# Kernel optimization log

Hardware: AMD Instinct MI355X
Metric: run time of the kernel (lower is better)

The kernel has to match this reference:

```python
import jax
import jax.numpy as jnp
from jax import lax
import numpy as np

D_MODEL = 1024
BATCH = 2
SEQ = 8192
DEPTH = 4

HEAD_DIM = 64
GROUP_HEADS = 4
GROUP_WIDTH = GROUP_HEADS * HEAD_DIM
D_MIX = 4 * GROUP_WIDTH
GLA_RANK = 16
GLA_TAU = 16.0
GLA_CHUNK = 64
GRID_W = 64
NA_ROWS_MAX = 8
NA_COLS = 16
LRU_CONV = 4
LRU_CONV_LEFT = 2
LRU_C = 8.0
DIL_PAIRS = ((128, 1), (512, 4), (2048, 16))
ROPE_THETA = 10000.0
D_FF = -(-8 * D_MODEL // (3 * 256)) * 256
EPS = 1e-6
SPLITS = (GROUP_WIDTH,) * 4 + (2 * GLA_RANK,) + (GROUP_WIDTH,) * 3 + (GROUP_WIDTH,) * 2 + (GROUP_WIDTH,) * 3
D_IN = sum(SPLITS)


def rmsnorm(x, g):
    xf = x.astype(jnp.float32)
    y = xf * lax.rsqrt(jnp.mean(xf * xf, axis=-1, keepdims=True) + EPS)
    return (y * g.astype(jnp.float32)).astype(x.dtype)


def to_heads(t):
    B, L, _ = t.shape
    return t.reshape(B, L, -1, HEAD_DIM).transpose(0, 2, 1, 3)


def from_heads(t):
    B, H, L, dh = t.shape
    return t.transpose(0, 2, 1, 3).reshape(B, L, H * dh)


def rope(t, cos, sin):
    t1, t2 = jnp.split(t, 2, axis=-1)
    c = cos.astype(t.dtype)
    s = sin.astype(t.dtype)
    return jnp.concatenate([t1 * c - t2 * s, t2 * c + t1 * s], axis=-1)


def gla_chunked(q, k, v, log_a):
    B, H, L, dk = q.shape
    dv = v.shape[-1]
    C = GLA_CHUNK
    n = L // C
    q, k, v, log_a = [t.reshape(B, H, n, C, -1) for t in (q, k, v, log_a)]
    b = jnp.cumsum(log_a, axis=3)
    b_last = b[:, :, :, C - 1:C, :]
    b_mid = b[:, :, :, C // 2 - 1:C // 2, :]
    att = jnp.einsum('bhnck,bhnsk->bhncs', q * jnp.exp(b - b_mid), k * jnp.exp(b_mid - b))
    tri = np.tril(np.ones((C, C), dtype=bool))
    att = jnp.where(tri, att, 0.0)
    o_intra = jnp.einsum('bhncs,bhnsv->bhncv', att, v)
    chunk_kv = jnp.einsum('bhnck,bhncv->bhnkv', k * jnp.exp(b_last - b), v)
    decay = jnp.exp(b_last[:, :, :, 0, :])

    def step(S, inp):
        kv_c, d_c = inp
        return S * d_c[..., None] + kv_c, S

    S0 = jnp.zeros((B, H, dk, dv), jnp.float32)
    _, S_prev = lax.scan(step, S0, (jnp.moveaxis(chunk_kv, 2, 0), jnp.moveaxis(decay, 2, 0)))
    S_prev = jnp.moveaxis(S_prev, 0, 2)
    o_inter = jnp.einsum('bhnck,bhnkv->bhncv', q * jnp.exp(b), S_prev)
    return (o_intra + o_inter).reshape(B, H, L, dv)


def gla_mixer(q, k, v, g, z, w_gate, b_gate, norm_g):
    B, L, _ = q.shape
    f32 = jnp.float32
    zl = z.astype(f32).reshape(B, L, 2, GLA_RANK)
    logit = jnp.einsum('bler,erc->eblc', zl, w_gate.astype(f32)) + b_gate.astype(f32)[:, None, None, :]
    log_a = jax.nn.log_sigmoid(logit) / GLA_TAU
    qh = to_heads(q).astype(f32) * (HEAD_DIM ** -0.5)
    kh = to_heads(k).astype(f32)
    vh = to_heads(v).astype(f32)
    flip = lambda t: jnp.flip(t, axis=2)
    o_f = gla_chunked(qh, kh, vh, to_heads(log_a[0]))
    o_b = flip(gla_chunked(flip(qh), flip(kh), flip(vh), flip(to_heads(log_a[1]))))
    o = o_f + o_b
    o = o * lax.rsqrt(jnp.mean(o * o, axis=-1, keepdims=True) + EPS)
    o = o * norm_g.astype(f32).reshape(GROUP_HEADS, 1, HEAD_DIM)
    return (from_heads(o) * jax.nn.silu(g.astype(f32))).astype(q.dtype)


def neighbourhood_attention(q, k, v, rpb):
    B, H, L, dh = q.shape
    rows = L // GRID_W
    kr = min(NA_ROWS_MAX, rows)
    grid = lambda t: t.reshape(B, H, rows, GRID_W, dh)
    qg, kg, vg = grid(q), grid(k), grid(v)
    r = np.arange(rows)
    row_idx = np.clip(r - kr // 2, 0, rows - kr)[:, None] + np.arange(kr)[None, :]
    k_rows = kg[:, :, row_idx]
    v_rows = vg[:, :, row_idx]
    c = np.arange(GRID_W)
    col_start = np.clip(c - NA_COLS // 2, 0, GRID_W - NA_COLS)
    col_ok = (c[None, :] >= col_start[:, None]) & (c[None, :] < col_start[:, None] + NA_COLS)
    dr = row_idx - r[:, None]
    dc = np.clip(c[None, :] - c[:, None], -(NA_COLS - 1), NA_COLS - 1)
    bias = rpb[:, (dr + NA_ROWS_MAX - 1)[:, None, :, None], (dc + NA_COLS - 1)[None, :, None, :]]
    s = jnp.einsum('bhrqd,bhrikd->bhrqik', qg, k_rows).astype(jnp.float32) * (dh ** -0.5)
    s = s + bias.astype(jnp.float32)
    s = jnp.where(col_ok[:, None, :], s, -jnp.inf)
    p = jax.nn.softmax(s.reshape(B, H, rows, GRID_W, kr * GRID_W), axis=-1).reshape(s.shape)
    o = jnp.einsum('bhrqik,bhrikd->bhrqd', p.astype(v.dtype), v_rows)
    return o.reshape(B, H, L, dh)


def linear_scan(a, u):
    def combine(left, right):
        a_l, u_l = left
        a_r, u_r = right
        return a_l * a_r, a_r * u_l + u_r
    return lax.associative_scan(combine, (a, u), axis=1)[1]


def rglru_mixer(xb, gate, conv_w, conv_b, w_a, b_a, w_x, b_x, lam):
    B, L, C = xb.shape
    f32 = jnp.float32
    xp = jnp.pad(xb.astype(f32), ((0, 0), (LRU_CONV_LEFT, LRU_CONV - 1 - LRU_CONV_LEFT), (0, 0)))
    xc = conv_b.astype(f32)
    for j in range(LRU_CONV):
        xc = xc + xp[:, j:j + L, :] * conv_w[j].astype(f32)
    xh = xc.reshape(B, L, GROUP_HEADS, HEAD_DIM)
    r = jax.nn.sigmoid(jnp.einsum('blhi,ehij->eblhj', xh, w_a.astype(f32)).reshape(2, B, L, C)
                       + b_a.astype(f32)[:, None, None, :])
    i = jax.nn.sigmoid(jnp.einsum('blhi,ehij->eblhj', xh, w_x.astype(f32)).reshape(2, B, L, C)
                       + b_x.astype(f32)[:, None, None, :])
    log_a = -LRU_C * r * jax.nn.softplus(-lam.astype(f32))[:, None, None, :]
    a = jnp.exp(log_a)
    u = jnp.sqrt(-jnp.expm1(2.0 * log_a)) * (i * xc[None])
    flip = lambda t: jnp.flip(t, axis=1)
    h = linear_scan(a[0], u[0]) + flip(linear_scan(flip(a[1]), flip(u[1])))
    return (h * jax.nn.gelu(gate.astype(f32))).astype(xb.dtype)


def band_attention(q, k, v, radius):
    lead = q.shape[:-2]
    n, dh = q.shape[-2], q.shape[-1]
    Q = radius
    nb = -(-n // Q)
    n_pad = nb * Q
    nl = len(lead)
    qb = jnp.pad(q, ((0, 0),) * nl + ((0, n_pad - n), (0, 0))).reshape(lead + (nb, Q, dh))
    padkv = lambda t: jnp.pad(t, ((0, 0),) * nl + ((Q, n_pad - n + Q), (0, 0))).reshape(lead + (nb + 2, Q, dh))
    kp, vp = padkv(k), padkv(v)
    band = lambda t: jnp.concatenate([t[..., 0:nb, :, :], t[..., 1:nb + 1, :, :], t[..., 2:nb + 2, :, :]], axis=-2)
    kb, vb = band(kp), band(vp)
    blk = np.arange(nb)[:, None, None]
    qpos = blk * Q + np.arange(Q)[None, :, None]
    kpos = blk * Q + np.arange(3 * Q)[None, None, :] - Q
    valid = (np.abs(kpos - qpos) <= radius) & (kpos >= 0) & (kpos < n)
    s = jnp.einsum('...bqd,...bkd->...bqk', qb, kb).astype(jnp.float32) * (dh ** -0.5)
    s = jnp.where(valid, s, -jnp.inf)
    m = jnp.max(s, axis=-1, keepdims=True)
    e = jnp.exp(s - m)
    den = jnp.sum(e, axis=-1, keepdims=True)
    o = jnp.einsum('...bqk,...bkd->...bqd', (e / den).astype(v.dtype), vb)
    lse = (m + jnp.log(den))[..., 0]
    o = o.reshape(lead + (n_pad, dh))[..., :n, :]
    lse = lse.reshape(lead + (n_pad,))[..., :n]
    return o, lse


def dilated_attention(q, k, v):
    B, H, L, dh = q.shape
    outs, lses = [], []
    for window, dil in DIL_PAIRS:
        radius = window // (2 * dil)
        n = L // dil
        sub = lambda t: t.reshape(B, H, n, dil, dh).transpose(0, 1, 3, 2, 4)
        o, lse = band_attention(sub(q), sub(k), sub(v), radius)
        outs.append(o.transpose(0, 1, 3, 2, 4).reshape(B, H, L, dh).astype(jnp.float32))
        lses.append(lse.transpose(0, 1, 3, 2).reshape(B, H, L))
    wts = jax.nn.softmax(jnp.stack(lses, axis=0), axis=0)
    return jnp.einsum('gbhl,gbhld->bhld', wts, jnp.stack(outs, axis=0)).astype(q.dtype)


def setup_inputs(seed: int = 0) -> dict:
    key = jax.random.key(seed)
    ks = jax.random.split(key, 24)
    f32 = jnp.float32
    nrm = lambda k, shape, scale: scale * jax.random.normal(k, shape, f32)
    gain = lambda k, d: 1.0 + 0.02 * jax.random.normal(k, (DEPTH, d), f32)
    u = jax.random.uniform(ks[14], (DEPTH, 2, GROUP_WIDTH), f32, 0.9, 0.999)
    return {
        "x": jax.random.normal(ks[0], (BATCH, SEQ, D_MODEL), f32),
        "mix_norm_pre": gain(ks[1], D_MODEL),
        "mix_norm_post": gain(ks[2], D_MODEL),
        "w_in": nrm(ks[3], (DEPTH, D_MODEL, D_IN), D_MODEL ** -0.5),
        "gla_w_gate": nrm(ks[4], (DEPTH, 2, GLA_RANK, GROUP_WIDTH), GLA_RANK ** -0.5),
        "gla_b_gate": nrm(ks[5], (DEPTH, 2, GROUP_WIDTH), 0.1),
        "gla_norm": gain(ks[6], GROUP_WIDTH),
        "na_rpb": nrm(ks[7], (DEPTH, GROUP_HEADS, 2 * NA_ROWS_MAX - 1, 2 * NA_COLS - 1), 0.1),
        "lru_conv_w": nrm(ks[8], (DEPTH, LRU_CONV, GROUP_WIDTH), LRU_CONV ** -0.5),
        "lru_conv_b": nrm(ks[9], (DEPTH, GROUP_WIDTH), 0.02),
        "lru_w_a": nrm(ks[10], (DEPTH, 2, GROUP_HEADS, HEAD_DIM, HEAD_DIM), HEAD_DIM ** -0.5),
        "lru_b_a": nrm(ks[11], (DEPTH, 2, GROUP_WIDTH), 0.1),
        "lru_w_x": nrm(ks[12], (DEPTH, 2, GROUP_HEADS, HEAD_DIM, HEAD_DIM), HEAD_DIM ** -0.5),
        "lru_b_x": nrm(ks[13], (DEPTH, 2, GROUP_WIDTH), 0.1),
        "lru_lambda": jnp.log(u) - jnp.log1p(-u),
        "w_out": nrm(ks[15], (DEPTH, D_MIX, D_MODEL), D_MIX ** -0.5),
        "ffn_norm_pre": gain(ks[16], D_MODEL),
        "ffn_norm_post": gain(ks[17], D_MODEL),
        "ffn_w_in": nrm(ks[18], (DEPTH, D_MODEL, 2 * D_FF), D_MODEL ** -0.5),
        "ffn_w_out": nrm(ks[19], (DEPTH, D_FF, D_MODEL), D_FF ** -0.5),
    }


# ... rest of the reference not shown
```

## Files before the change

kernel.hip:

```cpp
#include <hip/hip_runtime.h>
#include <hip/hip_cooperative_groups.h>
#include <cstdio>
#include <cstdint>
namespace cg = cooperative_groups;
namespace pg8 {
#define PG8_LAS __attribute__((address_space(3)))
typedef unsigned short bf16_t;
typedef short bf16x8 __attribute__((ext_vector_type(8)));
typedef float f32x4 __attribute__((ext_vector_type(4)));
typedef unsigned u32x4 __attribute__((ext_vector_type(4)));
constexpr int BM = 256, BK = 64, HALF = 128, HTB = HALF * BK * 2  , STAGE_BYTES = 8 * HTB, NXCD = 8, WGM = 8;

__host__ __device__ __forceinline__ int lds_byte(int r, int c) { const int st = (r >> 4) * 2 + (c >> 5), rr = r & 15, cc = c & 31, ob = rr * 64 + cc * 2; return st * 1024 + (ob ^ (((ob >> 9) & 1) << 5)); }
__host__ __device__ __forceinline__ void stage_rc(int b, int& R, int& C) { const int st = b / 1024, sb = b % 1024, swz = sb ^ (((sb >> 9) & 1) << 5); R = (st >> 1) * 16 + swz / 64; C = (st & 1) * 32 + (swz % 64) / 2; }
__host__ __device__ __forceinline__ int perm32(int rho) { const int n = rho >> 4, i = rho & 15; return 8 * (i >> 2) + 4 * n + (i & 3); }

struct Unit { int pm, pn; };
struct Gemm { const bf16_t* A; const bf16_t* Bt; int M, N, K; };

struct StaticOrder {
    int nM, nN, nwg, G, c;
    __host__ __device__ void init(int M, int N, int G_, int c_) { nM = M / BM; nN = N / BM; nwg = nM * nN; G = G_; c = c_; }
    __host__ __device__ bool next(int i, Unit& u) const {
        const long L = (long)i * G + c; if (L >= nwg) return false;
// ... 152 lines not shown
        for (int ai = 0; ai < 2; ++ai)
#pragma unroll
            for (int m = 0; m < 4; ++m) { bf16_t* rowp = O + (size_t)(row0 + ai * HALF + m * 16) * ldc;
#pragma unroll
                for (int bj = 0; bj < 2; ++bj) { const int col = col0 + bj * HALF; const f32x4 g = acc[ai][bj][m][0], up = acc[ai][bj][m][1];
                    float r[4];
#pragma unroll
                    for (int i = 0; i < 4; ++i) r[i] = g[i] * __builtin_amdgcn_rcpf(1.f + __expf(-g[i])) * up[i];
                    uint2 w; w.x = cvt_pk_bf16(r[0], r[1]); w.y = cvt_pk_bf16(r[2], r[3]);
                    *(uint2*)(rowp + (col >> 1)) = w; } }
    }
};
}

constexpr int L_SEQ = 8192, NB = 2, MTOK = NB * L_SEQ, DM = 1024, DIN = 3104, DIN_PAD = 3328, DFF = 2816, DEPTH = 4;
constexpr int C_QA = 0, C_KA = 256, C_VA = 512, C_GA = 768, C_ZA = 1024, C_QB = 1056, C_XC = 1824, C_GC = 2080, C_QD = 2336;
constexpr float EPS = 1e-6f;
constexpr size_t A256(size_t x) { return (x + 255) & ~(size_t)255; }
constexpr size_t WS_CTL = 0, CTL_BYTES = 65536;
constexpr size_t WS_ROPE = CTL_BYTES;
constexpr size_t WS_LRUW = WS_ROPE + A256((size_t)L_SEQ * 32 * 8);
constexpr size_t WS_WIN  = WS_LRUW + A256((size_t)DEPTH * 2 * 2 * 4 * 4096 * 2);
constexpr size_t WS_WOUT = WS_WIN + (size_t)DEPTH * DIN_PAD * DM * 2;
constexpr size_t WS_WF1  = WS_WOUT + (size_t)DEPTH * DM * DM * 2;
constexpr size_t WS_WF2  = WS_WF1 + (size_t)DEPTH * 2 * DFF * DM * 2;
constexpr size_t WS_H    = WS_WF2 + (size_t)DEPTH * DM * DFF * 2;
constexpr size_t WS_P    = WS_H + (size_t)MTOK * DM * 2;
constexpr size_t WS_GLA  = WS_P + (size_t)MTOK * DIN * 2;
constexpr size_t WS_GDEC = WS_GLA + (size_t)2048 * 4096 * 4;
constexpr size_t WS_LRUA = WS_GDEC + (size_t)2048 * 64 * 4;
constexpr size_t WS_LRUH = WS_LRUA + (size_t)2 * 2 * 128 * 256 * 4;
constexpr size_t WS_DAP  = WS_LRUH + (size_t)2 * 2 * 128 * 256 * 4;
constexpr size_t WS_DAL  = WS_DAP + (size_t)3 * MTOK * 256 * 2;
constexpr size_t WS_END  = WS_DAL + (size_t)3 * MTOK * 4 * 4;

constexpr int LDS_BYTES = 147456;
constexpr int NTHR = 512;

typedef unsigned short u16;
typedef short bf16x8 __attribute__((ext_vector_type(8)));
typedef float f32x4 __attribute__((ext_vector_type(4)));
typedef unsigned u32x4 __attribute__((ext_vector_type(4)));

struct Params { const float* in[20]; float* out; unsigned char* ws; int ph_lo, ph_hi; };
typedef const Params __attribute__((address_space(4)))* PP;
__device__ __forceinline__ PP get_pp() { PP p = (PP)__builtin_amdgcn_kernarg_segment_ptr(); asm volatile("" : "+s"(p)); return p; }

__device__ __forceinline__ unsigned f2bf(float f) { unsigned u = __float_as_uint(f); return (u + 0x7fffu + ((u >> 16) & 1u)) >> 16; }
__device__ __forceinline__ float bf2f(unsigned h) { return __uint_as_float(h << 16); }
__device__ __forceinline__ unsigned pk2(float lo, float hi) { return f2bf(lo) | (f2bf(hi) << 16); }
__device__ __forceinline__ float blo(unsigned w) { return __uint_as_float(w << 16); }
__device__ __forceinline__ float bhi(unsigned w) { return __uint_as_float(w & 0xffff0000u); }
#define UNPACK8(v, f) do { f[0] = blo(v.x); f[1] = bhi(v.x); f[2] = blo(v.y); f[3] = bhi(v.y); f[4] = blo(v.z); f[5] = bhi(v.z); f[6] = blo(v.w); f[7] = bhi(v.w); } while (0)
#define PACK8(v, f) do { v.x = pk2(f[0], f[1]); v.y = pk2(f[2], f[3]); v.z = pk2(f[4], f[5]); v.w = pk2(f[6], f[7]); } while (0)
__device__ __forceinline__ f32x4 mfma16(bf16x8 a, bf16x8 b, f32x4 c) { return __builtin_amdgcn_mfma_f32_16x16x32_bf16(a, b, c, 0, 0, 0); }
__device__ __forceinline__ bf16x8 ldfrag(const u16* p) { return *(const bf16x8*)p; }
__device__ __forceinline__ float wave_sum(float v) {
#pragma unroll
    for (int o = 1; o < 64; o <<= 1) v += __shfl_xor(v, o);
    return v;
}
__device__ __forceinline__ float rcpf_(float x) { return __builtin_amdgcn_rcpf(x); }
__device__ __forceinline__ float sigmoidf_(float x) { return rcpf_(1.f + __expf(-x)); }
__device__ __forceinline__ float softplusf_(float x) { return fmaxf(x, 0.f) + __logf(1.f + __expf(-fabsf(x))); }
__device__ __forceinline__ float logsigmoidf_(float x) { return -softplusf_(-x); }
__device__ __forceinline__ float gelu_tanh(float x) { const float u = 0.7978845608028654f * (x + 0.044715f * x * x * x); return x * sigmoidf_(2.f * u); }

// ... 150 lines not shown
                const float msafe = (mnew == -INFINITY) ? 0.f : mnew;
                const float alpha = __expf(mrow[j] - msafe);
                float sum = 0.f;
#pragma unroll
                for (int n = 0; n < 4; ++n) { const float p = __expf(s[n][j] - msafe); sum += p; Ps[(16 * hw + 4 * fq + j) * LP + 16 * n + fr] = (u16)f2bf(p); }
                sum += __shfl_xor(sum, 1); sum += __shfl_xor(sum, 2); sum += __shfl_xor(sum, 4); sum += __shfl_xor(sum, 8);
                lrow[j] = lrow[j] * alpha + sum; mrow[j] = mnew;
#pragma unroll
                for (int nd = 0; nd < 4; ++nd) o[nd][j] *= alpha;
            }
        }
        __syncthreads();
        if (bvalid) {
#pragma unroll
            for (int kk = 0; kk < 2; ++kk) if (2 * kk + 1 >= ntlo && 2 * kk <= nthi) { const bf16x8 ap = ldfrag(Ps + (16 * hw + fr) * LP + 32 * kk + fq * 8);
#pragma unroll
                for (int nd = 0; nd < 4; ++nd) o[nd] = mfma16(ap, ldfrag(Vt + (16 * nd + fr) * LP + 32 * kk + fq * 8), o[nd]); }
        }
    }
#undef KB_INFO
#pragma unroll
    for (int j = 0; j < 4; ++j) {
        const int q = 16 * hw + 4 * fq + j; const int tok = qtok0 + qstr * q; const float inv = rcpf_(lrow[j]);
        if (TYPE == 0) { u16* y = (u16*)(pp->ws + WS_H) + (rowbase + tok) * DM + 256 + h * 64;
#pragma unroll
            for (int nd = 0; nd < 4; ++nd) y[16 * nd + fr] = (u16)f2bf(o[nd][j] * inv); }
        else { u16* d = (u16*)(pp->ws + WS_DAP) + ((size_t)br * MTOK + rowbase + tok) * 256 + h * 64;
#pragma unroll
            for (int nd = 0; nd < 4; ++nd) d[16 * nd + fr] = (u16)f2bf(o[nd][j] * inv);
            if (fr == 0) ((float*)(pp->ws + WS_DAL))[((size_t)br * MTOK + rowbase + tok) * 4 + h] = mrow[j] + __logf(lrow[j]); }
    }
}

constexpr int GL_LA = 0;
constexpr int GL_ZS = GL_LA + 64 * FP * 4;
constexpr int GL_WG = GL_ZS + 4096;
constexpr int GL_BG = GL_WG + 4096;
constexpr int GL_SEG = GL_BG + 256;
constexpr int GL_T0 = GL_SEG + 2048;
constexpr int GL_TB = 64 * LP * 2;
constexpr int GL_END = GL_T0 + 6 * GL_TB;
__device__ __forceinline__ void gla_decay(int layer, int e, int b, int h, int n, unsigned char* lds, int tid) {
    PP pp = get_pp();
    float* LA = (float*)(lds + GL_LA); float* ZS = (float*)(lds + GL_ZS); float* WG = (float*)(lds + GL_WG); float* BG = (float*)(lds + GL_BG); float* SEG = (float*)(lds + GL_SEG);
    const u16* pbuf = (const u16*)(pp->ws + WS_P);
    const size_t tok0 = (size_t)b * L_SEQ + n * 64;
    for (int i = tid; i < 1024; i += NTHR) { const int c = i >> 4, rr = i & 15; ZS[i] = bf2f(pbuf[(tok0 + c) * DIN + C_ZA + e * 16 + rr]); }
    for (int i = tid; i < 1024; i += NTHR) { const int rr = i >> 6, ch = i & 63; WG[i] = pp->in[4][(((size_t)layer * 2 + e) * 16 + rr) * 256 + h * 64 + ch]; }
    if (tid < 64) BG[tid] = pp->in[5][((size_t)layer * 2 + e) * 256 + h * 64 + tid];
    __syncthreads();
    const int ch = tid & 63, seg = tid >> 6;
    float la[8];
#pragma unroll
    for (int i = 0; i < 8; ++i) { const int c = seg * 8 + i; float acc = BG[ch];
#pragma unroll
        for (int rr = 0; rr < 16; ++rr) acc += ZS[c * 16 + rr] * WG[rr * 64 + ch];
        la[i] = logsigmoidf_(acc) * (1.f / 16.f); }
    if (e == 0) {
#pragma unroll
        for (int i = 1; i < 8; ++i) la[i] += la[i - 1];
        SEG[seg * 64 + ch] = la[7];
    } else {
#pragma unroll
        for (int i = 6; i >= 0; --i) la[i] += la[i + 1];
        SEG[seg * 64 + ch] = la[0];
    }
    __syncthreads();
    float pre = 0.f;
    for (int s2 = 0; s2 < 8; ++s2) { const bool before = (e == 0) ? (s2 < seg) : (s2 > seg); if (before) pre += SEG[s2 * 64 + ch]; }
#pragma unroll
    for (int i = 0; i < 8; ++i) LA[(seg * 8 + i) * FP + ch] = la[i] + pre;
    __syncthreads();
}

__device__ __forceinline__ void gla1_unit(int layer, int uidx, unsigned char* lds, int tid) {
    PP pp = get_pp();
    const int e = uidx >> 10, rem = uidx & 1023, b = rem >> 9, h = (rem >> 7) & 3, n = rem & 127;
    const int lane = tid & 63, w = tid >> 6, fr = lane & 15, fq = lane >> 4;
    float* LA = (float*)(lds + GL_LA);
    u16* KdT = (u16*)(lds + GL_T0); u16* Vt = KdT + 64 * LP;
    const u16* pbuf = (const u16*)(pp->ws + WS_P);
    const size_t tok0 = (size_t)b * L_SEQ + n * 64;
    __syncthreads();
    gla_decay(layer, e, b, h, n, lds, tid);
    const int clast = (e == 0) ? 63 : 0;
    if (tid < 64) ((float*)(pp->ws + WS_GDEC))[(size_t)uidx * 64 + tid] = __expf(LA[clast * FP + tid]);
    { const int c = tid >> 3, kc = tid & 7; const u16* src = pbuf + (tok0 + c) * DIN + h * 64 + 8 * kc;
      const u32x4 kv = *(const u32x4*)(src + C_KA), vv = *(const u32x4*)(src + C_VA);
      float kf[8]; UNPACK8(kv, kf);
#pragma unroll
      for (int j = 0; j < 8; ++j) { const int k = 8 * kc + j; KdT[k * LP + c] = (u16)f2bf(kf[j] * __expf(LA[clast * FP + k] - LA[c * FP + k])); }
      u16* vt = Vt + (8 * kc) * LP + c;
      vt[0 * LP] = (u16)(vv.x & 0xffff); vt[1 * LP] = (u16)(vv.x >> 16); vt[2 * LP] = (u16)(vv.y & 0xffff); vt[3 * LP] = (u16)(vv.y >> 16);
      vt[4 * LP] = (u16)(vv.z & 0xffff); vt[5 * LP] = (u16)(vv.z >> 16); vt[6 * LP] = (u16)(vv.w & 0xffff); vt[7 * LP] = (u16)(vv.w >> 16); }
    __syncthreads();
    float* kvout = (float*)(pp->ws + WS_GLA) + (size_t)uidx * 4096;
#pragma unroll
    for (int t = 0; t < 2; ++t) { const int mt = w >> 1, nt = (w & 1) * 2 + t; f32x4 acc = (f32x4){0.f, 0.f, 0.f, 0.f};
#pragma unroll
        for (int kk = 0; kk < 2; ++kk) acc = mfma16(ldfrag(KdT + (16 * mt + fr) * LP + 32 * kk + 8 * fq), ldfrag(Vt + (16 * nt + fr) * LP + 32 * kk + 8 * fq), acc);
#pragma unroll
        for (int j = 0; j < 4; ++j) kvout[(16 * mt + 4 * fq + j) * 64 + 16 * nt + fr] = acc[j]; }
}

__device__ __forceinline__ void gla2_scan(int gt, int ngt) {
    PP pp = get_pp();
    float* KV = (float*)(pp->ws + WS_GLA); const float* DEC = (const float*)(pp->ws + WS_GDEC);
    for (int idx = gt; idx < 16 * 4096; idx += ngt) {
        const int seq = idx >> 12, kvi = idx & 4095, k = kvi >> 6; const int e = seq >> 3;
        float S = 0.f;
#pragma unroll 4
        for (int i = 0; i < 128; ++i) { const int n = e ? 127 - i : i; const size_t u = (size_t)seq * 128 + n;
            const float t = KV[u * 4096 + kvi]; const float d = DEC[u * 64 + k]; KV[u * 4096 + kvi] = S; S = S * d + t; }
    }
}

__device__ __forceinline__ void gla3_unit(int layer, int uidx, unsigned char* lds, int tid) {
    PP pp = get_pp();
    const int b = uidx >> 9, h = (uidx >> 7) & 3, n = uidx & 127;
    const int lane = tid & 63, w = tid >> 6, fr = lane & 15, fq = lane >> 4;
    float* LA = (float*)(lds + GL_LA);
    u16* Qe = (u16*)(lds + GL_T0); u16* Ke = Qe + 64 * LP; u16* Qb = Ke + 64 * LP; u16* St = Qb + 64 * LP; u16* Vt = St + 64 * LP; u16* At = Vt + 64 * LP;
    const u16* pbuf = (const u16*)(pp->ws + WS_P);
    const size_t tok0 = (size_t)b * L_SEQ + n * 64;
    const int mt = w >> 1;
    f32x4 oacc[2]; oacc[0] = (f32x4){0.f, 0.f, 0.f, 0.f}; oacc[1] = oacc[0];
    for (int e = 0; e < 2; ++e) {
        __syncthreads();
        gla_decay(layer, e, b, h, n, lds, tid);
        { const int c = tid >> 3, kc = tid & 7; const u16* src = pbuf + (tok0 + c) * DIN + h * 64 + 8 * kc;
          const u32x4 qv = *(const u32x4*)(src + C_QA), kv = *(const u32x4*)(src + C_KA);
          float qf[8], kf[8], a[8], bb[8], cc[8]; UNPACK8(qv, qf); UNPACK8(kv, kf);
#pragma unroll
          for (int j = 0; j < 8; ++j) { const int k = 8 * kc + j; const float bv = LA[c * FP + k], bm = LA[32 * FP + k];
              a[j] = qf[j] * 0.125f * __expf(bv - bm); bb[j] = kf[j] * __expf(bm - bv); cc[j] = qf[j] * 0.125f * __expf(bv); }
          u32x4 o; PACK8(o, a); *(u32x4*)(Qe + c * LP + 8 * kc) = o; PACK8(o, bb); *(u32x4*)(Ke + c * LP + 8 * kc) = o; PACK8(o, cc); *(u32x4*)(Qb + c * LP + 8 * kc) = o;
          if (e == 0) { const u32x4 vv = *(const u32x4*)(src + C_VA); u16* vt = Vt + (8 * kc) * LP + c;
              vt[0 * LP] = (u16)(vv.x & 0xffff); vt[1 * LP] = (u16)(vv.x >> 16); vt[2 * LP] = (u16)(vv.y & 0xffff); vt[3 * LP] = (u16)(vv.y >> 16);
              vt[4 * LP] = (u16)(vv.z & 0xffff); vt[5 * LP] = (u16)(vv.z >> 16); vt[6 * LP] = (u16)(vv.w & 0xffff); vt[7 * LP] = (u16)(vv.w >> 16); }
          const float* Sg = (const float*)(pp->ws + WS_GLA) + ((size_t)((e * 2 + b) * 4 + h) * 128 + n) * 4096;
          { const int k = tid >> 3, vc = tid & 7;
            const f32x4 s0 = *(const f32x4*)(Sg + k * 64 + 8 * vc), s1 = *(const f32x4*)(Sg + k * 64 + 8 * vc + 4);
            u16* st = St + (8 * vc) * LP + k;
            st[0 * LP] = (u16)f2bf(s0.x); st[1 * LP] = (u16)f2bf(s0.y); st[2 * LP] = (u16)f2bf(s0.z); st[3 * LP] = (u16)f2bf(s0.w);
            st[4 * LP] = (u16)f2bf(s1.x); st[5 * LP] = (u16)f2bf(s1.y); st[6 * LP] = (u16)f2bf(s1.z); st[7 * LP] = (u16)f2bf(s1.w); } }
        __syncthreads();
#pragma unroll
        for (int t = 0; t < 2; ++t) { const int nt = (w & 1) * 2 + t; f32x4 acc = (f32x4){0.f, 0.f, 0.f, 0.f};
#pragma unroll
            for (int kk = 0; kk < 2; ++kk) acc = mfma16(ldfrag(Qe + (16 * mt + fr) * LP + 32 * kk + 8 * fq), ldfrag(Ke + (16 * nt + fr) * LP + 32 * kk + 8 * fq), acc);
#pragma unroll
            for (int j = 0; j < 4; ++j) { const int c = 16 * mt + 4 * fq + j, s = 16 * nt + fr; const bool ok = (e == 0) ? (s <= c) : (s >= c);
                At[c * LP + s] = (u16)f2bf(ok ? acc[j] : 0.f); } }
        __syncthreads();
#pragma unroll
        for (int t = 0; t < 2; ++t) { const int nt = (w & 1) * 2 + t;
#pragma unroll
            for (int kk = 0; kk < 2; ++kk) {
                oacc[t] = mfma16(ldfrag(At + (16 * mt + fr) * LP + 32 * kk + 8 * fq), ldfrag(Vt + (16 * nt + fr) * LP + 32 * kk + 8 * fq), oacc[t]);
                oacc[t] = mfma16(ldfrag(Qb + (16 * mt + fr) * LP + 32 * kk + 8 * fq), ldfrag(St + (16 * nt + fr) * LP + 32 * kk + 8 * fq), oacc[t]); } }
    }
    __syncthreads();
#pragma unroll
    for (int t = 0; t < 2; ++t) { const int nt = (w & 1) * 2 + t;
#pragma unroll
        for (int j = 0; j < 4; ++j) LA[(16 * mt + 4 * fq + j) * FP + 16 * nt + fr] = oacc[t][j]; }
    __syncthreads();
    { const int c = tid >> 3, vc = tid & 7; float ov[8]; float ss = 0.f;
#pragma unroll
      for (int j = 0; j < 8; ++j) { ov[j] = LA[c * FP + 8 * vc + j]; ss += ov[j] * ov[j]; }
      ss += __shfl_xor(ss, 1); ss += __shfl_xor(ss, 2); ss += __shfl_xor(ss, 4);
      const float rs = rsqrtf(ss * (1.f / 64.f) + EPS);
      const u32x4 gv = *(const u32x4*)(pbuf + (tok0 + c) * DIN + C_GA + h * 64 + 8 * vc); float gf[8]; UNPACK8(gv, gf);
      const float* ng = pp->in[6] + (size_t)layer * 256 + h * 64 + 8 * vc;
#pragma unroll
      for (int j = 0; j < 8; ++j) ov[j] = ov[j] * rs * ng[j] * (gf[j] * sigmoidf_(gf[j]));
      u32x4 o; PACK8(o, ov);
      *(u32x4*)((u16*)(pp->ws + WS_H) + (tok0 + c) * DM + h * 64 + 8 * vc) = o; }
}

constexpr int LR_XF = 0;
constexpr int LR_XB = LR_XF + 64 * FP * 4;
constexpr int LR_A = LR_XB + 64 * LP * 2;
constexpr int LR_U = LR_A + 2 * 64 * FP * 4;
constexpr int LR_END = LR_U + 2 * 64 * FP * 4;
template <int PASS>
__device__ __forceinline__ void lru_unit(int layer, int uidx, unsigned char* lds, int tid) {
    PP pp = get_pp();
    const int b = uidx >> 9, n = (uidx >> 2) & 127, h = uidx & 3;
    const int lane = tid & 63, w = tid >> 6, fr = lane & 15, fq = lane >> 4;
    float* XF = (float*)(lds + LR_XF); u16* XB = (u16*)(lds + LR_XB); float* AS = (float*)(lds + LR_A); float* US = (float*)(lds + LR_U);
    const u16* pbuf = (const u16*)(pp->ws + WS_P);
    const size_t rowbase = (size_t)b * L_SEQ; const int t0 = n * 64;
    __syncthreads();
    { const int t = tid >> 3, cc = tid & 7; const int chg = h * 64 + 8 * cc;
      float acc[8];
#pragma unroll
      for (int j = 0; j < 8; ++j) acc[j] = pp->in[9][(size_t)layer * 256 + chg + j];
#pragma unroll
      for (int jj = 0; jj < 4; ++jj) { const int tt = t0 + t - 2 + jj;
          if (tt >= 0 && tt < L_SEQ) { const u32x4 xv = *(const u32x4*)(pbuf + (rowbase + tt) * DIN + C_XC + chg); float xf[8]; UNPACK8(xv, xf);
              const float* cw = pp->in[8] + ((size_t)layer * 4 + jj) * 256 + chg;
#pragma unroll
// ... 154 lines not shown
        int bid = blockIdx.x; asm volatile("" : "+s"(bid));
        int G = gridDim.x; asm volatile("" : "+s"(G));
        PG8_LAS unsigned char* l3 = (PG8_LAS unsigned char*)lds_raw; asm volatile("" : "+s"(l3));
        unsigned char* lds = (unsigned char*)l3;
        const int lane = tid & 63, wave = tid >> 6;
        const int gw = bid * 8 + wave, ngw = G * 8;
        const int gt = bid * NTHR + tid, ngt = G * NTHR;
        if (ph == 0) prologue(tid, lane, wave, bid, G);
        else {
            const int l = (ph - 1) / 9, t = (ph - 1) % 9;
#ifndef SKIP_G1
            if (t == 0 || t == 4 || t == 7) {
                pg8::Gemm g; pg8::EpiStore E;
                if (t == 0) { g = pg8::Gemm{(const u16*)(ws + WS_H), (const u16*)(ws + WS_WIN) + (size_t)l * DIN_PAD * DM, MTOK, DIN_PAD, DM}; E = pg8::EpiStore{(u16*)(ws + WS_P), DIN, DIN}; }
                else if (t == 4) { g = pg8::Gemm{(const u16*)(ws + WS_H), (const u16*)(ws + WS_WOUT) + (size_t)l * DM * DM, MTOK, DM, DM}; E = pg8::EpiStore{(u16*)(ws + WS_P), DM, DM}; }
                else { g = pg8::Gemm{(const u16*)(ws + WS_P), (const u16*)(ws + WS_WF2) + (size_t)l * DM * DFF, MTOK, DM, DFF}; E = pg8::EpiStore{(u16*)(ws + WS_GLA), DM, DM}; }
                pg8::StaticOrder S; S.init(g.M, g.N, G, bid);
                for (int rep = 0; rep < R_G; ++rep) pg8::gemm_phase<pg8::EpiStore, pg8::StaticOrder, true, true>(l3, g, S, E, tid);
            } else
#endif
#ifndef SKIP_G3
            if (t == 6) {
                pg8::Gemm g{(const u16*)(ws + WS_H), (const u16*)(ws + WS_WF1) + (size_t)l * 2 * DFF * DM, MTOK, 2 * DFF, DM};
                pg8::EpiSwiGLU E{(u16*)(ws + WS_P), DFF};
                pg8::StaticOrder S; S.init(g.M, g.N, G, bid);
                for (int rep = 0; rep < R_G; ++rep) pg8::gemm_phase<pg8::EpiSwiGLU, pg8::StaticOrder, true, true>(l3, g, S, E, tid);
            } else
#endif
#ifndef SKIP_M1
            if (t == 1) {
                const int half = tid >> 8, ht = tid & 255; unsigned char* hl = lds + half * ATT_HALF_BYTES;
                for (int rep = 0; rep < R_NA; ++rep) for (int pi = bid; pi < 512; pi += G) attn_unit<0>(l, 2 * pi + half, hl, ht);
                for (int rep = 0; rep < R_DA; ++rep) for (int pi = bid; pi < 1536; pi += G) attn_unit<1>(l, 2 * pi + half, hl, ht);
                for (int rep = 0; rep < R_GLA1; ++rep) for (int u = bid; u < 2048; u += G) gla1_unit(l, u, lds, tid);
                for (int rep = 0; rep < R_LRU1; ++rep) for (int u = bid; u < 1024; u += G) lru_unit<1>(l, u, lds, tid);
            } else
#endif
            if (t == 2) {
                gla2_scan(gt, ngt);
                lru2_scan(gt, ngt);
            } else
#ifndef SKIP_M3
            if (t == 3) {
                for (int rep = 0; rep < R_GLA3; ++rep) for (int u = bid; u < 1024; u += G) gla3_unit(l, u, lds, tid);
                for (int rep = 0; rep < R_LRU3; ++rep) for (int u = bid; u < 1024; u += G) lru_unit<3>(l, u, lds, tid);
                for (int rep = 0; rep < R_DAC; ++rep) da_combine(gt, ngt);
            } else
#endif
            if (t == 5) {
                row_pass(1, l == 0 ? pp->in[0] : pp->out, pp->out, (const u16*)(ws + WS_P), pp->in[2] + (size_t)l * DM, pp->in[16] + (size_t)l * DM, (u16*)(ws + WS_H), gw, ngw, lane);
            } else if (t == 8) {
                row_pass(1, pp->out, pp->out, (const u16*)(ws + WS_GLA), pp->in[17] + (size_t)l * DM, (l + 1 < DEPTH) ? pp->in[1] + (size_t)(l + 1) * DM : nullptr, (u16*)(ws + WS_H), gw, ngw, lane);
            }
        }
        if (PROBE_MASK && ph > 0 && ((PROBE_MASK >> ((ph - 1) % 9)) & 1) && !again) { again = 1; --ph; GSYNC(); continue; }
        again = 0;
        for (int xs = 0; xs < XSYNC; ++xs) GSYNC();
        if (ph + 1 < ph_hi) { if (ph == 0) grid.sync(); else GSYNC(); }
    }
}

#ifndef N_LAUNCH_MODE
#define N_LAUNCH_MODE 1
#endif
constexpr int N_PHASES = 1 + 9 * DEPTH;
extern "C" void kernel_launch(void* const* d_in, const int* in_sizes, int n_in, void* d_out, int out_size, void* d_ws, size_t ws_size, hipStream_t stream) {
    static int grid = 0;
// ... 26 lines not shown
```

Baseline: 3.799 ms.

## Fuse both GLA directions per unit and cache decay cumsums in workspace

```diff
diff --git a/kernel.hip b/kernel.hip
--- a/kernel.hip
+++ b/kernel.hip
@@ -208,7 +208,8 @@
 constexpr size_t WS_LRUH = WS_LRUA + (size_t)2 * 2 * 128 * 256 * 4;
 constexpr size_t WS_DAP  = WS_LRUH + (size_t)2 * 2 * 128 * 256 * 4;
 constexpr size_t WS_DAL  = WS_DAP + (size_t)3 * MTOK * 256 * 2;
-constexpr size_t WS_END  = WS_DAL + (size_t)3 * MTOK * 4 * 4;
+constexpr size_t WS_GB   = WS_DAL + (size_t)3 * MTOK * 4 * 4;
+constexpr size_t WS_END  = WS_GB + (size_t)2048 * 4096 * 4;
 
 constexpr int LDS_BYTES = 147456;
 constexpr int NTHR = 512;
@@ -425,75 +426,66 @@
     }
 }
 
-constexpr int GL_LA = 0;
-constexpr int GL_ZS = GL_LA + 64 * FP * 4;
-constexpr int GL_WG = GL_ZS + 4096;
-constexpr int GL_BG = GL_WG + 4096;
-constexpr int GL_SEG = GL_BG + 256;
-constexpr int GL_T0 = GL_SEG + 2048;
-constexpr int GL_TB = 64 * LP * 2;
-constexpr int GL_END = GL_T0 + 6 * GL_TB;
-__device__ __forceinline__ void gla_decay(int layer, int e, int b, int h, int n, unsigned char* lds, int tid) {
+constexpr int G1_ZS = 0;
+constexpr int G1_WG = G1_ZS + 8192;
+constexpr int G1_BG = G1_WG + 8192;
+constexpr int G1_SEG = G1_BG + 512;
+constexpr int G1_LA = G1_SEG + 4096;
+constexpr int G1_T = G1_LA + 2 * 64 * FP * 4;
+__device__ __forceinline__ void gla1_unit(int layer, int uidx, unsigned char* lds, int tid) {
     PP pp = get_pp();
-    float* LA = (float*)(lds + GL_LA); float* ZS = (float*)(lds + GL_ZS); float* WG = (float*)(lds + GL_WG); float* BG = (float*)(lds + GL_BG); float* SEG = (float*)(lds + GL_SEG);
+    const int b = uidx >> 9, h = (uidx >> 7) & 3, n = uidx & 127;
+    const int lane = tid & 63, w = tid >> 6, fr = lane & 15, fq = lane >> 4;
+    float* ZS = (float*)(lds + G1_ZS); float* WG = (float*)(lds + G1_WG); float* BG = (float*)(lds + G1_BG); float* SEG = (float*)(lds + G1_SEG); float* LA = (float*)(lds + G1_LA);
+    u16* KdT = (u16*)(lds + G1_T); u16* Vt = KdT + 2 * 64 * LP;
     const u16* pbuf = (const u16*)(pp->ws + WS_P);
     const size_t tok0 = (size_t)b * L_SEQ + n * 64;
-    for (int i = tid; i < 1024; i += NTHR) { const int c = i >> 4, rr = i & 15; ZS[i] = bf2f(pbuf[(tok0 + c) * DIN + C_ZA + e * 16 + rr]); }
-    for (int i = tid; i < 1024; i += NTHR) { const int rr = i >> 6, ch = i & 63; WG[i] = pp->in[4][(((size_t)layer * 2 + e) * 16 + rr) * 256 + h * 64 + ch]; }
-    if (tid < 64) BG[tid] = pp->in[5][((size_t)layer * 2 + e) * 256 + h * 64 + tid];
+    __syncthreads();
+    { const int c = tid >> 3, part = tid & 7; const uint2 zz = *(const uint2*)(pbuf + (tok0 + c) * DIN + C_ZA + 4 * part);
+      float* z = ZS + c * 32 + 4 * part; z[0] = blo(zz.x); z[1] = bhi(zz.x); z[2] = blo(zz.y); z[3] = bhi(zz.y);
+#pragma unroll
+      for (int q = 0; q < 4; ++q) { const int i = tid + 512 * q; const int e = i >> 10, rr = (i >> 6) & 15, ch = i & 63; WG[i] = pp->in[4][(((size_t)layer * 2 + e) * 16 + rr) * 256 + h * 64 + ch]; }
+      if (tid < 128) { const int e = tid >> 6, ch = tid & 63; BG[tid] = pp->in[5][((size_t)layer * 2 + e) * 256 + h * 64 + ch]; } }
     __syncthreads();
     const int ch = tid & 63, seg = tid >> 6;
-    float la[8];
-#pragma unroll
-    for (int i = 0; i < 8; ++i) { const int c = seg * 8 + i; float acc = BG[ch];
-#pragma unroll
-        for (int rr = 0; rr < 16; ++rr) acc += ZS[c * 16 + rr] * WG[rr * 64 + ch];
-        la[i] = logsigmoidf_(acc) * (1.f / 16.f); }
-    if (e == 0) {
-#pragma unroll
-        for (int i = 1; i < 8; ++i) la[i] += la[i - 1];
-        SEG[seg * 64 + ch] = la[7];
-    } else {
-#pragma unroll
-        for (int i = 6; i >= 0; --i) la[i] += la[i + 1];
-        SEG[seg * 64 + ch] = la[0];
-    }
-    __syncthreads();
-    float pre = 0.f;
-    for (int s2 = 0; s2 < 8; ++s2) { const bool before = (e == 0) ? (s2 < seg) : (s2 > seg); if (before) pre += SEG[s2 * 64 + ch]; }
-#pragma unroll
-    for (int i = 0; i < 8; ++i) LA[(seg * 8 + i) * FP + ch] = la[i] + pre;
-    __syncthreads();
-}
-
-__device__ __forceinline__ void gla1_unit(int layer, int uidx, unsigned char* lds, int tid) {
-    PP pp = get_pp();
-    const int e = uidx >> 10, rem = uidx & 1023, b = rem >> 9, h = (rem >> 7) & 3, n = rem & 127;
-    const int lane = tid & 63, w = tid >> 6, fr = lane & 15, fq = lane >> 4;
-    float* LA = (float*)(lds + GL_LA);
-    u16* KdT = (u16*)(lds + GL_T0); u16* Vt = KdT + 64 * LP;
-    const u16* pbuf = (const u16*)(pp->ws + WS_P);
-    const size_t tok0 = (size_t)b * L_SEQ + n * 64;
-    __syncthreads();
-    gla_decay(layer, e, b, h, n, lds, tid);
-    const int clast = (e == 0) ? 63 : 0;
-    if (tid < 64) ((float*)(pp->ws + WS_GDEC))[(size_t)uidx * 64 + tid] = __expf(LA[clast * FP + tid]);
+    float la0[8], la1[8];
+#pragma unroll
+    for (int i = 0; i < 8; ++i) { const int c = seg * 8 + i; float a0 = BG[ch], a1 = BG[64 + ch];
+#pragma unroll
+        for (int rr = 0; rr < 16; ++rr) { a0 += ZS[c * 32 + rr] * WG[rr * 64 + ch]; a1 += ZS[c * 32 + 16 + rr] * WG[1024 + rr * 64 + ch]; }
+        la0[i] = logsigmoidf_(a0) * (1.f / 16.f); la1[i] = logsigmoidf_(a1) * (1.f / 16.f); }
+#pragma unroll
+    for (int i = 1; i < 8; ++i) la0[i] += la0[i - 1];
+#pragma unroll
+    for (int i = 6; i >= 0; --i) la1[i] += la1[i + 1];
+    SEG[seg * 64 + ch] = la0[7]; SEG[512 + seg * 64 + ch] = la1[0];
+    __syncthreads();
+    { float pre0 = 0.f, pre1 = 0.f;
+#pragma unroll
+      for (int s2 = 0; s2 < 8; ++s2) { if (s2 < seg) pre0 += SEG[s2 * 64 + ch]; if (s2 > seg) pre1 += SEG[512 + s2 * 64 + ch]; }
+      float* gb0 = (float*)(pp->ws + WS_GB) + (size_t)uidx * 4096; float* gb1 = gb0 + (size_t)1024 * 4096;
+#pragma unroll
+      for (int i = 0; i < 8; ++i) { const int c = seg * 8 + i; const float v0 = la0[i] + pre0, v1 = la1[i] + pre1;
+          LA[c * FP + ch] = v0; LA[(64 + c) * FP + ch] = v1; gb0[c * 64 + ch] = v0; gb1[c * 64 + ch] = v1; } }
+    __syncthreads();
+    if (tid < 128) { const int e = tid >> 6, k = tid & 63; ((float*)(pp->ws + WS_GDEC))[((size_t)e * 1024 + uidx) * 64 + k] = __expf(LA[(e * 64 + (e ? 0 : 63)) * FP + k]); }
     { const int c = tid >> 3, kc = tid & 7; const u16* src = pbuf + (tok0 + c) * DIN + h * 64 + 8 * kc;
       const u32x4 kv = *(const u32x4*)(src + C_KA), vv = *(const u32x4*)(src + C_VA);
       float kf[8]; UNPACK8(kv, kf);
 #pragma unroll
-      for (int j = 0; j < 8; ++j) { const int k = 8 * kc + j; KdT[k * LP + c] = (u16)f2bf(kf[j] * __expf(LA[clast * FP + k] - LA[c * FP + k])); }
-      u16* vt = Vt + (8 * kc) * LP + c;
-      vt[0 * LP] = (u16)(vv.x & 0xffff); vt[1 * LP] = (u16)(vv.x >> 16); vt[2 * LP] = (u16)(vv.y & 0xffff); vt[3 * LP] = (u16)(vv.y >> 16);
-      vt[4 * LP] = (u16)(vv.z & 0xffff); vt[5 * LP] = (u16)(vv.z >> 16); vt[6 * LP] = (u16)(vv.w & 0xffff); vt[7 * LP] = (u16)(vv.w >> 16); }
-    __syncthreads();
-    float* kvout = (float*)(pp->ws + WS_GLA) + (size_t)uidx * 4096;
-#pragma unroll
-    for (int t = 0; t < 2; ++t) { const int mt = w >> 1, nt = (w & 1) * 2 + t; f32x4 acc = (f32x4){0.f, 0.f, 0.f, 0.f};
-#pragma unroll
-        for (int kk = 0; kk < 2; ++kk) acc = mfma16(ldfrag(KdT + (16 * mt + fr) * LP + 32 * kk + 8 * fq), ldfrag(Vt + (16 * nt + fr) * LP + 32 * kk + 8 * fq), acc);
-#pragma unroll
-        for (int j = 0; j < 4; ++j) kvout[(16 * mt + 4 * fq + j) * 64 + 16 * nt + fr] = acc[j]; }
+      for (int j = 0; j < 8; ++j) { const int k = 8 * kc + j;
+          KdT[k * LP + c] = (u16)f2bf(kf[j] * __expf(LA[63 * FP + k] - LA[c * FP + k]));
+          KdT[(64 + k) * LP + c] = (u16)f2bf(kf[j] * __expf(LA[64 * FP + k] - LA[(64 + c) * FP + k])); }
+      u16* vt = Vt + (8 * kc) * LP + c; VT_SCATTER(vt, vv); }
+    __syncthreads();
+    { const int e = w >> 2, mt = w & 3;
+      const bf16x8 a0 = ldfrag(KdT + (e * 64 + 16 * mt + fr) * LP + 8 * fq), a1 = ldfrag(KdT + (e * 64 + 16 * mt + fr) * LP + 32 + 8 * fq);
+      float* kvout = (float*)(pp->ws + WS_GLA) + ((size_t)e * 1024 + uidx) * 4096;
+#pragma unroll
+      for (int nt = 0; nt < 4; ++nt) { f32x4 acc = (f32x4){0.f, 0.f, 0.f, 0.f};
+          acc = mfma16(a0, ldfrag(Vt + (16 * nt + fr) * LP + 8 * fq), acc); acc = mfma16(a1, ldfrag(Vt + (16 * nt + fr) * LP + 32 + 8 * fq), acc);
+#pragma unroll
+          for (int j = 0; j < 4; ++j) kvout[(16 * mt + 4 * fq + j) * 64 + 16 * nt + fr] = acc[j]; } }
 }
 
 __device__ __forceinline__ void gla2_scan(int gt, int ngt) {
@@ -508,60 +500,65 @@
     }
 }
 
+constexpr int G3_TB = 64 * LP * 2;
+constexpr int G3_OS = 11 * G3_TB;
 __device__ __forceinline__ void gla3_unit(int layer, int uidx, unsigned char* lds, int tid) {
     PP pp = get_pp();
     const int b = uidx >> 9, h = (uidx >> 7) & 3, n = uidx & 127;
     const int lane = tid & 63, w = tid >> 6, fr = lane & 15, fq = lane >> 4;
-    float* LA = (float*)(lds + GL_LA);
-    u16* Qe = (u16*)(lds + GL_T0); u16* Ke = Qe + 64 * LP; u16* Qb = Ke + 64 * LP; u16* St = Qb + 64 * LP; u16* Vt = St + 64 * LP; u16* At = Vt + 64 * LP;
+    u16* T = (u16*)lds;
+    u16* Vt = T + 10 * 64 * LP; float* OS = (float*)(lds + G3_OS);
     const u16* pbuf = (const u16*)(pp->ws + WS_P);
     const size_t tok0 = (size_t)b * L_SEQ + n * 64;
-    const int mt = w >> 1;
-    f32x4 oacc[2]; oacc[0] = (f32x4){0.f, 0.f, 0.f, 0.f}; oacc[1] = oacc[0];
-    for (int e = 0; e < 2; ++e) {
-        __syncthreads();
-        gla_decay(layer, e, b, h, n, lds, tid);
-        { const int c = tid >> 3, kc = tid & 7; const u16* src = pbuf + (tok0 + c) * DIN + h * 64 + 8 * kc;
-          const u32x4 qv = *(const u32x4*)(src + C_QA), kv = *(const u32x4*)(src + C_KA);
-          float qf[8], kf[8], a[8], bb[8], cc[8]; UNPACK8(qv, qf); UNPACK8(kv, kf);
-#pragma unroll
-          for (int j = 0; j < 8; ++j) { const int k = 8 * kc + j; const float bv = LA[c * FP + k], bm = LA[32 * FP + k];
-              a[j] = qf[j] * 0.125f * __expf(bv - bm); bb[j] = kf[j] * __expf(bm - bv); cc[j] = qf[j] * 0.125f * __expf(bv); }
-          u32x4 o; PACK8(o, a); *(u32x4*)(Qe + c * LP + 8 * kc) = o; PACK8(o, bb); *(u32x4*)(Ke + c * LP + 8 * kc) = o; PACK8(o, cc); *(u32x4*)(Qb + c * LP + 8 * kc) = o;
-          if (e == 0) { const u32x4 vv = *(const u32x4*)(src + C_VA); u16* vt = Vt + (8 * kc) * LP + c;
-              vt[0 * LP] = (u16)(vv.x & 0xffff); vt[1 * LP] = (u16)(vv.x >> 16); vt[2 * LP] = (u16)(vv.y & 0xffff); vt[3 * LP] = (u16)(vv.y >> 16);
-              vt[4 * LP] = (u16)(vv.z & 0xffff); vt[5 * LP] = (u16)(vv.z >> 16); vt[6 * LP] = (u16)(vv.w & 0xffff); vt[7 * LP] = (u16)(vv.w >> 16); }
-          const float* Sg = (const float*)(pp->ws + WS_GLA) + ((size_t)((e * 2 + b) * 4 + h) * 128 + n) * 4096;
-          { const int k = tid >> 3, vc = tid & 7;
-            const f32x4 s0 = *(const f32x4*)(Sg + k * 64 + 8 * vc), s1 = *(const f32x4*)(Sg + k * 64 + 8 * vc + 4);
-            u16* st = St + (8 * vc) * LP + k;
-            st[0 * LP] = (u16)f2bf(s0.x); st[1 * LP] = (u16)f2bf(s0.y); st[2 * LP] = (u16)f2bf(s0.z); st[3 * LP] = (u16)f2bf(s0.w);
-            st[4 * LP] = (u16)f2bf(s1.x); st[5 * LP] = (u16)f2bf(s1.y); st[6 * LP] = (u16)f2bf(s1.z); st[7 * LP] = (u16)f2bf(s1.w); } }
-        __syncthreads();
-#pragma unroll
-        for (int t = 0; t < 2; ++t) { const int nt = (w & 1) * 2 + t; f32x4 acc = (f32x4){0.f, 0.f, 0.f, 0.f};
-#pragma unroll
-            for (int kk = 0; kk < 2; ++kk) acc = mfma16(ldfrag(Qe + (16 * mt + fr) * LP + 32 * kk + 8 * fq), ldfrag(Ke + (16 * nt + fr) * LP + 32 * kk + 8 * fq), acc);
-#pragma unroll
-            for (int j = 0; j < 4; ++j) { const int c = 16 * mt + 4 * fq + j, s = 16 * nt + fr; const bool ok = (e == 0) ? (s <= c) : (s >= c);
-                At[c * LP + s] = (u16)f2bf(ok ? acc[j] : 0.f); } }
-        __syncthreads();
-#pragma unroll
-        for (int t = 0; t < 2; ++t) { const int nt = (w & 1) * 2 + t;
-#pragma unroll
-            for (int kk = 0; kk < 2; ++kk) {
-                oacc[t] = mfma16(ldfrag(At + (16 * mt + fr) * LP + 32 * kk + 8 * fq), ldfrag(Vt + (16 * nt + fr) * LP + 32 * kk + 8 * fq), oacc[t]);
-                oacc[t] = mfma16(ldfrag(Qb + (16 * mt + fr) * LP + 32 * kk + 8 * fq), ldfrag(St + (16 * nt + fr) * LP + 32 * kk + 8 * fq), oacc[t]); } }
-    }
-    __syncthreads();
-#pragma unroll
-    for (int t = 0; t < 2; ++t) { const int nt = (w & 1) * 2 + t;
-#pragma unroll
-        for (int j = 0; j < 4; ++j) LA[(16 * mt + 4 * fq + j) * FP + 16 * nt + fr] = oacc[t][j]; }
+    __syncthreads();
+    { const int c = tid >> 3, kc = tid & 7; const u16* src = pbuf + (tok0 + c) * DIN + h * 64 + 8 * kc;
+      const u32x4 qv = *(const u32x4*)(src + C_QA), kv = *(const u32x4*)(src + C_KA), vv = *(const u32x4*)(src + C_VA);
+      float qf[8], kf[8]; UNPACK8(qv, qf); UNPACK8(kv, kf);
+#pragma unroll
+      for (int e = 0; e < 2; ++e) {
+          const float* gb = (const float*)(pp->ws + WS_GB) + ((size_t)e * 1024 + uidx) * 4096;
+          const f32x4 b0 = *(const f32x4*)(gb + c * 64 + 8 * kc), b1 = *(const f32x4*)(gb + c * 64 + 8 * kc + 4);
+          const f32x4 m0 = *(const f32x4*)(gb + 32 * 64 + 8 * kc), m1 = *(const f32x4*)(gb + 32 * 64 + 8 * kc + 4);
+          const float bv[8] = {b0.x, b0.y, b0.z, b0.w, b1.x, b1.y, b1.z, b1.w}; const float bm[8] = {m0.x, m0.y, m0.z, m0.w, m1.x, m1.y, m1.z, m1.w};
+          float a[8], bb[8], cc[8];
+#pragma unroll
+          for (int j = 0; j < 8; ++j) { a[j] = qf[j] * 0.125f * __expf(bv[j] - bm[j]); bb[j] = kf[j] * __expf(bm[j] - bv[j]); cc[j] = qf[j] * 0.125f * __expf(bv[j]); }
+          u32x4 o; PACK8(o, a); *(u32x4*)(T + ((0 + e) * 64 + c) * LP + 8 * kc) = o; PACK8(o, bb); *(u32x4*)(T + ((2 + e) * 64 + c) * LP + 8 * kc) = o; PACK8(o, cc); *(u32x4*)(T + ((4 + e) * 64 + c) * LP + 8 * kc) = o;
+          const float* Sg = (const float*)(pp->ws + WS_GLA) + ((size_t)e * 1024 + uidx) * 4096;
+          const f32x4 s0 = *(const f32x4*)(Sg + c * 64 + 8 * kc), s1 = *(const f32x4*)(Sg + c * 64 + 8 * kc + 4);
+          u16* st = T + ((6 + e) * 64 + 8 * kc) * LP + c;
+          st[0 * LP] = (u16)f2bf(s0.x); st[1 * LP] = (u16)f2bf(s0.y); st[2 * LP] = (u16)f2bf(s0.z); st[3 * LP] = (u16)f2bf(s0.w);
+          st[4 * LP] = (u16)f2bf(s1.x); st[5 * LP] = (u16)f2bf(s1.y); st[6 * LP] = (u16)f2bf(s1.z); st[7 * LP] = (u16)f2bf(s1.w); }
+      u16* vt = Vt + (8 * kc) * LP + c; VT_SCATTER(vt, vv); }
+    __syncthreads();
+    { const int e = w >> 2, mt = w & 3;
+      const u16* Qe = T + (0 + e) * 64 * LP; const u16* Ke = T + (2 + e) * 64 * LP; u16* At = T + (8 + e) * 64 * LP;
+      const bf16x8 a0 = ldfrag(Qe + (16 * mt + fr) * LP + 8 * fq), a1 = ldfrag(Qe + (16 * mt + fr) * LP + 32 + 8 * fq);
+#pragma unroll
+      for (int nt = 0; nt < 4; ++nt) { f32x4 acc = (f32x4){0.f, 0.f, 0.f, 0.f};
+          acc = mfma16(a0, ldfrag(Ke + (16 * nt + fr) * LP + 8 * fq), acc); acc = mfma16(a1, ldfrag(Ke + (16 * nt + fr) * LP + 32 + 8 * fq), acc);
+#pragma unroll
+          for (int j = 0; j < 4; ++j) { const int c = 16 * mt + 4 * fq + j, s = 16 * nt + fr; const bool ok = (e == 0) ? (s <= c) : (s >= c);
+              At[c * LP + s] = (u16)f2bf(ok ? acc[j] : 0.f); } } }
+    __syncthreads();
+    { const int mt = w >> 1;
+      f32x4 oacc[2]; oacc[0] = (f32x4){0.f, 0.f, 0.f, 0.f}; oacc[1] = oacc[0];
+#pragma unroll
+      for (int e = 0; e < 2; ++e) { const u16* At = T + (8 + e) * 64 * LP; const u16* Qb = T + (4 + e) * 64 * LP; const u16* St = T + (6 + e) * 64 * LP;
+#pragma unroll
+          for (int kk = 0; kk < 2; ++kk) { const bf16x8 aA = ldfrag(At + (16 * mt + fr) * LP + 32 * kk + 8 * fq), aQ = ldfrag(Qb + (16 * mt + fr) * LP + 32 * kk + 8 * fq);
+#pragma unroll
+              for (int t = 0; t < 2; ++t) { const int nt = (w & 1) * 2 + t;
+                  oacc[t] = mfma16(aA, ldfrag(Vt + (16 * nt + fr) * LP + 32 * kk + 8 * fq), oacc[t]);
+                  oacc[t] = mfma16(aQ, ldfrag(St + (16 * nt + fr) * LP + 32 * kk + 8 * fq), oacc[t]); } } }
+#pragma unroll
+      for (int t = 0; t < 2; ++t) { const int nt = (w & 1) * 2 + t;
+#pragma unroll
+          for (int j = 0; j < 4; ++j) OS[(16 * mt + 4 * fq + j) * FP + 16 * nt + fr] = oacc[t][j]; } }
     __syncthreads();
     { const int c = tid >> 3, vc = tid & 7; float ov[8]; float ss = 0.f;
 #pragma unroll
-      for (int j = 0; j < 8; ++j) { ov[j] = LA[c * FP + 8 * vc + j]; ss += ov[j] * ov[j]; }
+      for (int j = 0; j < 8; ++j) { ov[j] = OS[c * FP + 8 * vc + j]; ss += ov[j] * ov[j]; }
       ss += __shfl_xor(ss, 1); ss += __shfl_xor(ss, 2); ss += __shfl_xor(ss, 4);
       const float rs = rsqrtf(ss * (1.f / 64.f) + EPS);
       const u32x4 gv = *(const u32x4*)(pbuf + (tok0 + c) * DIN + C_GA + h * 64 + 8 * vc); float gf[8]; UNPACK8(gv, gf);
@@ -782,7 +779,7 @@
                 const int half = tid >> 8, ht = tid & 255; unsigned char* hl = lds + half * ATT_HALF_BYTES;
                 for (int rep = 0; rep < R_NA; ++rep) for (int pi = bid; pi < 512; pi += G) attn_unit<0>(l, 2 * pi + half, hl, ht);
                 for (int rep = 0; rep < R_DA; ++rep) for (int pi = bid; pi < 1536; pi += G) attn_unit<1>(l, 2 * pi + half, hl, ht);
-                for (int rep = 0; rep < R_GLA1; ++rep) for (int u = bid; u < 2048; u += G) gla1_unit(l, u, lds, tid);
+                for (int rep = 0; rep < R_GLA1; ++rep) for (int u = bid; u < 1024; u += G) gla1_unit(l, u, lds, tid);
                 for (int rep = 0; rep < R_LRU1; ++rep) for (int u = bid; u < 1024; u += G) lru_unit<1>(l, u, lds, tid);
             } else
 #endif
```

Result: faster. 3.608 ms (-5.0%).
